# Kernel tuning notes

Measured on AMD Instinct MI355X. Metric: run time of the kernel, lower is better.

## Reference

```python
"""One inference step of a 2-layer hybrid decoder trunk with Hymba-style parallel head groups.

Each layer: sandwich RMSNorm around (i) a token-mixing sub-layer whose single combined input
projection feeds four parallel mixers (multi-scale causal pooling | Conformer convolution module |
chunked causal spatial-gating MLP | short gated convolution), concatenated into one output
projection, and (ii) a dense squared-ReLU MLP. Prompt and sample requests share all weights.

Inputs:
  x_prompt    (BATCH, SEQ, D_MODEL)          positions 0..SEQ-1 (new sequences)
  x_sample    (DEC_BATCH, DEC_SEQ, D_MODEL)  positions PAST_LEN..PAST_LEN+DEC_SEQ-1
  state_pool  (DEPTH, DEC_BATCH, POOL_BUF, GROUP_WIDTH)       last 15 pooling-mixer input rows
  state_conv  (DEPTH, DEC_BATCH, CONV_WIDTH-1, GROUP_WIDTH)   last 30 GLU outputs (depthwise conv input)
  state_short (DEPTH, DEC_BATCH, SHORT_WIDTH-1, GROUP_WIDTH)  last 2 gated rows C*h (short conv input)
  weights with a leading DEPTH axis.
Returns the tuple
  (y_prompt (BATCH, SEQ, D_MODEL),
   y_sample (DEC_BATCH, DEC_SEQ, D_MODEL),
   new_pool_prompt  (DEPTH, BATCH, 15, 256),      new_pool_sample  (DEPTH, DEC_BATCH, 15, 256),
   new_conv_prompt  (DEPTH, BATCH, 30, 256),      new_conv_sample  (DEPTH, DEC_BATCH, 30, 256),
   new_short_prompt (DEPTH, BATCH, 2, 256),       new_short_sample (DEPTH, DEC_BATCH, 2, 256),
   chunk_v_sample   (DEPTH, DEC_BATCH, DEC_SEQ, 256))  normalised v rows opening the new 128-chunk
"""
import jax, jax.numpy as jnp
from jax import lax

D_MODEL = 1024
BATCH = 8
SEQ = 2048
DEPTH = 2
DEC_BATCH = 128
DEC_SEQ = 4
PAST_LEN = 16384

MIX_WIDTH = D_MODEL
N_MIXERS = 4
GROUP_WIDTH = MIX_WIDTH // N_MIXERS
N_SUB = 4
SUB_DIM = GROUP_WIDTH // N_SUB
POOL_WINDOWS = (2, 4, 8, 16)
POOL_BUF = max(POOL_WINDOWS) - 1
CONV_WIDTH = 31
SHORT_WIDTH = 3
CHUNK = 128
D_FF = 4 * D_MODEL
EPS = 1e-6
IN_WIDTH = GROUP_WIDTH * (1 + 2 + 2 + 3)


def rms_norm(x, g):
    xf = x.astype(jnp.float32)
    y = xf * lax.rsqrt(jnp.mean(xf * xf, axis=-1, keepdims=True) + EPS)
    return (y * g.astype(jnp.float32)).astype(x.dtype)


def layer_norm(x, g, b):
    xf = x.astype(jnp.float32)
    mu = jnp.mean(xf, axis=-1, keepdims=True)
    xc = xf - mu
    var = jnp.mean(xc * xc, axis=-1, keepdims=True)
    y = xc * lax.rsqrt(var + EPS) * g.astype(jnp.float32) + b.astype(jnp.float32)
    return y.astype(x.dtype)


def causal_depthwise_conv(x, buf, w):
    """x (B,T,C), buf (B,K-1,C) previous inputs, w (K,C); y[t] = sum_k w[k] * in[t-K+1+k]."""
    ext = jnp.concatenate([buf.astype(x.dtype), x], axis=1)
    k = w.shape[0]
    y = lax.conv_general_dilated(ext, w.astype(ext.dtype)[:, None, :], window_strides=(1,),
                                 padding="VALID", dimension_numbers=("NWC", "WIO", "NWC"),
                                 feature_group_count=x.shape[-1])
    return y, ext[:, ext.shape[1] - (k - 1):]


def pool_mixer(a, buf, pos0, w_pool, scale):
    """Multi-scale trailing mean pooling minus identity, per-group linear map, per-channel scale.
    a (B,T,256), buf (B,15,256), w_pool (4,64,64), scale (256,)."""
    bn, t, _ = a.shape
    p = POOL_BUF
    ext = jnp.concatenate([buf.astype(jnp.float32), a.astype(jnp.float32)], axis=1)
    cs = jnp.concatenate([jnp.zeros((bn, 1, GROUP_WIDTH), jnp.float32),
                          jnp.cumsum(ext, axis=1)], axis=1)
    pos = pos0 + jnp.arange(t)
    cur = ext[:, p:]
    outs = []
    for gi, w in enumerate(POOL_WINDOWS):
        sl = slice(gi * SUB_DIM, (gi + 1) * SUB_DIM)
        win_sum = cs[:, p + 1:p + 1 + t, sl] - cs[:, p + 1 - w:p + 1 - w + t, sl]
        cnt = jnp.minimum(w, pos + 1).astype(jnp.float32)[None, :, None]
        outs.append(win_sum / cnt - cur[..., sl])
    d = jnp.stack(outs, axis=2)
    y = jnp.einsum("btgc,gcd->btgd", d, w_pool.astype(jnp.float32)).reshape(bn, t, GROUP_WIDTH)
    y = y * scale.astype(jnp.float32)
    return y.astype(a.dtype), ext[:, ext.shape[1] - p:].astype(a.dtype)


def conformer_conv(z, buf, conv_w, conv_b, ln_g, ln_b):
    """GLU -> causal depthwise conv (31) -> per-head LayerNorm -> swish. z (B,T,512)."""
    p, gate = jnp.split(z, 2, axis=-1)
    g = p * jax.nn.sigmoid(gate)
    c, new_buf = causal_depthwise_conv(g, buf, conv_w)
    c = c + conv_b
    bn, t, _ = c.shape
    c = layer_norm(c.reshape(bn, t, N_SUB, SUB_DIM), ln_g.reshape(N_SUB, SUB_DIM),
                   ln_b.reshape(N_SUB, SUB_DIM))
    return jax.nn.silu(c).reshape(bn, t, GROUP_WIDTH), new_buf


def chunk_spatial_gating(z, ln_g, ln_b, w_s, b_s):
    """u * (W_s v + b) within 128-aligned chunks, W_s lower-triangular per head. z (B,T,512).
    The first local row is a chunk start (positions 0 and PAST_LEN are multiples of CHUNK)."""
    bn, t, _ = z.shape
    u, v = jnp.split(z, 2, axis=-1)
    v = layer_norm(v.reshape(bn, t, N_SUB, SUB_DIM), ln_g.reshape(N_SUB, SUB_DIM),
                   ln_b.reshape(N_SUB, SUB_DIM))
    n_chunks = -(-t // CHUNK)
    pad = n_chunks * CHUNK - t
    vp = jnp.pad(v, ((0, 0), (0, pad), (0, 0), (0, 0))).reshape(bn, n_chunks, CHUNK, N_SUB, SUB_DIM)
    mask = jnp.tril(jnp.ones((CHUNK, CHUNK), dtype=bool))
    w_causal = jnp.where(mask[None], w_s, jnp.zeros((), w_s.dtype))
    s = jnp.einsum("hts,bnshd->bnthd", w_causal, vp) + jnp.transpose(b_s)[None, None, :, :, None]
    s = s.reshape(bn, n_chunks * CHUNK, N_SUB, SUB_DIM)[:, :t].reshape(bn, t, GROUP_WIDTH)
    return u * s, v.reshape(bn, t, GROUP_WIDTH)


def short_gated_conv(z, buf, w):
    """B * conv3(C * h), z (B,T,768) = [B | C | h]."""
    bg, cg, h = jnp.split(z, 3, axis=-1)
    c, new_buf = causal_depthwise_conv(cg * h, buf, w)
    return bg * c, new_buf


def decoder_layer(x, pos0, pool_buf, conv_buf, short_buf, g_mix_pre, g_mix_post, g_ffn_pre,
                  g_ffn_post, w_in, w_out, w_pool, pool_scale, conv_w, conv_b, conv_ln_g,
                  conv_ln_b, sgu_ln_g, sgu_ln_b, sgu_w, sgu_b, short_w, w_up, w_down):
    gw = GROUP_WIDTH
    h = rms_norm(x, g_mix_pre)
    z = h @ w_in
    y_a, nb_pool = pool_mixer(z[..., :gw], pool_buf, pos0, w_pool, pool_scale)
    y_b, nb_conv = conformer_conv(z[..., gw:3 * gw], conv_buf, conv_w, conv_b, conv_ln_g, conv_ln_b)
    y_c, v_rows = chunk_spatial_gating(z[..., 3 * gw:5 * gw], sgu_ln_g, sgu_ln_b, sgu_w, sgu_b)
    y_d, nb_short = short_gated_conv(z[..., 5 * gw:], short_buf, short_w)
    o = jnp.concatenate([y_a, y_b, y_c, y_d], axis=-1) @ w_out
    x = x + rms_norm(o, g_mix_post)
    f = rms_norm(x, g_ffn_pre)
    f = jnp.square(jax.nn.relu(f @ w_up)) @ w_down
    x = x + rms_norm(f, g_ffn_post)
    return x, nb_pool, nb_conv, nb_short, v_rows


def setup_inputs(seed: int = 0) -> dict:
    key = jax.random.key(seed)
    ks = jax.random.split(key, 24)

    def nrm(k, shape, scale):
        return jax.random.normal(k, shape, jnp.float32) * scale

    return {
        "x_prompt": nrm(ks[0], (BATCH, SEQ, D_MODEL), 1.0),
        "x_sample": nrm(ks[1], (DEC_BATCH, DEC_SEQ, D_MODEL), 1.0),
        "state_pool": nrm(ks[2], (DEPTH, DEC_BATCH, POOL_BUF, GROUP_WIDTH), 1.0),
        "state_conv": nrm(ks[3], (DEPTH, DEC_BATCH, CONV_WIDTH - 1, GROUP_WIDTH), 0.5),
        "state_short": nrm(ks[4], (DEPTH, DEC_BATCH, SHORT_WIDTH - 1, GROUP_WIDTH), 1.0),
        "norm_mix_pre": 1.0 + nrm(ks[5], (DEPTH, D_MODEL), 0.1),
        "norm_mix_post": 1.0 + nrm(ks[6], (DEPTH, D_MODEL), 0.1),
        "norm_ffn_pre": 1.0 + nrm(ks[7], (DEPTH, D_MODEL), 0.1),
        "norm_ffn_post": 1.0 + nrm(ks[8], (DEPTH, D_MODEL), 0.1),
        "w_in": nrm(ks[9], (DEPTH, D_MODEL, IN_WIDTH), D_MODEL ** -0.5),
        "w_out": nrm(ks[10], (DEPTH, MIX_WIDTH, D_MODEL), MIX_WIDTH ** -0.5),
        "w_pool": nrm(ks[11], (DEPTH, N_SUB, SUB_DIM, SUB_DIM), SUB_DIM ** -0.5),
        "pool_scale": 1.0 + nrm(ks[12], (DEPTH, GROUP_WIDTH), 0.1),
        "conv_w": nrm(ks[13], (DEPTH, CONV_WIDTH, GROUP_WIDTH), CONV_WIDTH ** -0.5),
        "conv_b": nrm(ks[14], (DEPTH, GROUP_WIDTH), 0.01),
        "conv_ln_g": 1.0 + nrm(ks[15], (DEPTH, GROUP_WIDTH), 0.1),
        "conv_ln_b": nrm(ks[16], (DEPTH, GROUP_WIDTH), 0.01),
        "sgu_ln_g": 1.0 + nrm(ks[17], (DEPTH, GROUP_WIDTH), 0.1),
        "sgu_ln_b": nrm(ks[18], (DEPTH, GROUP_WIDTH), 0.01),
        "sgu_w": nrm(ks[19], (DEPTH, N_SUB, CHUNK, CHUNK), CHUNK ** -0.5),
        "sgu_b": 1.0 + nrm(ks[20], (DEPTH, N_SUB, CHUNK), 0.1),
        "short_w": nrm(ks[21], (DEPTH, SHORT_WIDTH, GROUP_WIDTH), SHORT_WIDTH ** -0.5),
        "w_ffn_up": nrm(ks[22], (DEPTH, D_MODEL, D_FF), D_MODEL ** -0.5),
        "w_ffn_down": nrm(ks[23], (DEPTH, D_FF, D_MODEL), D_FF ** -0.5),
    }


def reference(x_prompt, x_sample, state_pool, state_conv, state_short, norm_mix_pre,
              norm_mix_post, norm_ffn_pre, norm_ffn_post, w_in, w_out, w_pool, pool_scale,
              conv_w, conv_b, conv_ln_g, conv_ln_b, sgu_ln_g, sgu_ln_b, sgu_w, sgu_b, short_w,
              w_ffn_up, w_ffn_down):
    bp = x_prompt.shape[0]
    yp = x_prompt
    ys = x_sample
    pool_p, pool_s, conv_p, conv_s, short_p, short_s, v_s = [], [], [], [], [], [], []
    for l in range(DEPTH):
        params = (norm_mix_pre[l], norm_mix_post[l], norm_ffn_pre[l], norm_ffn_post[l], w_in[l],
                  w_out[l], w_pool[l], pool_scale[l], conv_w[l], conv_b[l], conv_ln_g[l],
                  conv_ln_b[l], sgu_ln_g[l], sgu_ln_b[l], sgu_w[l], sgu_b[l], short_w[l],
                  w_ffn_up[l], w_ffn_down[l])
        yp, pa, pb, pd, _ = decoder_layer(
            yp, 0,
            jnp.zeros((bp, POOL_BUF, GROUP_WIDTH), yp.dtype),
            jnp.zeros((bp, CONV_WIDTH - 1, GROUP_WIDTH), yp.dtype),
            jnp.zeros((bp, SHORT_WIDTH - 1, GROUP_WIDTH), yp.dtype),
            *params)
        ys, sa, sb, sd, sv = decoder_layer(ys, PAST_LEN, state_pool[l], state_conv[l],
                                           state_short[l], *params)
        pool_p.append(pa); pool_s.append(sa)
        conv_p.append(pb); conv_s.append(sb)
        short_p.append(pd); short_s.append(sd)
        v_s.append(sv)
    return (yp, ys, jnp.stack(pool_p), jnp.stack(pool_s), jnp.stack(conv_p), jnp.stack(conv_s),
            jnp.stack(short_p), jnp.stack(short_s), jnp.stack(v_s))
```

## Files before the change

kernel.hip:

```cpp
#include <hip/hip_runtime.h>
#include <hip/hip_cooperative_groups.h>
#include <cstdio>
#include <cstdint>
namespace pg8 {
#define PG8_LAS __attribute__((address_space(3)))
typedef unsigned short bf16_t;
typedef short bf16x8 __attribute__((ext_vector_type(8)));
typedef float f32x4 __attribute__((ext_vector_type(4)));
typedef unsigned u32x4 __attribute__((ext_vector_type(4)));
constexpr int KPAD = 64;
constexpr int BM = 256, BK = 64, HALF = 128, HTB = HALF * BK * 2  , STAGE_BYTES = 8 * HTB, NXCD = 8, WGM = 8;

__host__ __device__ __forceinline__ int lds_byte(int r, int c) { const int st = (r >> 4) * 2 + (c >> 5), rr = r & 15, cc = c & 31, ob = rr * 64 + cc * 2; return st * 1024 + (ob ^ (((ob >> 9) & 1) << 5)); }
__host__ __device__ __forceinline__ void stage_rc(int b, int& R, int& C) { const int st = b / 1024, sb = b % 1024, swz = sb ^ (((sb >> 9) & 1) << 5); R = (st >> 1) * 16 + swz / 64; C = (st & 1) * 32 + (swz % 64) / 2; }
__host__ __device__ __forceinline__ int perm32(int rho) { const int n = rho >> 4, i = rho & 15; return 8 * (i >> 2) + 4 * n + (i & 3); }

struct Unit { int pm, pn; };
struct Gemm { const bf16_t* A; const bf16_t* Bt; int M, N, K, lda, ldb; };

struct StaticOrder {
    int nM, nN, nwg, G, c;
    __host__ __device__ void init(int M, int N, int G_, int c_) { nM = M / BM; nN = N / BM; nwg = nM * nN; G = G_; c = c_; }
    __host__ __device__ bool next(int i, Unit& u) const {
        const long L = (long)i * G + c; if (L >= nwg) return false;
        int wgid = (int)L; { const int q = nwg / NXCD, r = nwg % NXCD, xcd = wgid % NXCD, off = wgid / NXCD; wgid = (xcd < r ? xcd * (q + 1) : r * (q + 1) + (xcd - r) * q) + off; }
        const int nig = WGM * nN, gid = wgid / nig, fm = gid * WGM, gsz = (nM - fm) < WGM ? (nM - fm) : WGM;
        u.pm = fm + ((wgid % nig) % gsz); u.pn = (wgid % nig) / gsz; return true;
    }
    __device__ __forceinline__ void a_ready(const Unit&) const {}
    __device__ __forceinline__ void done(const Unit&) const {}
};

__device__ __forceinline__ unsigned cvt_pk_bf16(float lo, float hi) { unsigned r; asm volatile("v_cvt_pk_bf16_f32 %0, %1, %2" : "=v"(r) : "v"(lo), "v"(hi)); return r; }
__device__ __forceinline__ float relu_sq(float x) { float r; asm volatile("v_max_f32 %0, 0, %1" : "=v"(r) : "v"(x)); return r * r; }
__device__ __forceinline__ void st16_wt(void* p, u32x4 v) { asm volatile("global_store_dwordx4 %0, %1, off sc1" :: "v"(p), "v"(v) : "memory"); }
template <int ACT  > struct EpiBf16 {
    static constexpr bool PERM = true, AFTER_DRAIN = false;
    bf16_t* O; int ldc;
    __device__ __forceinline__ void operator()(const f32x4 (&acc)[2][2][4][2], const Unit& u, int wr, int wc, int fr, int fq) const {
        const int row0 = u.pm * BM + wr * 64 + fr; const int col0 = u.pn * BM + wc * 32 + 8 * fq;
#pragma unroll
        for (int ai = 0; ai < 2; ++ai)
#pragma unroll
            for (int m = 0; m < 4; ++m) { bf16_t* rowp = O + (size_t)(row0 + ai * HALF + m * 16) * ldc + col0;
#pragma unroll
                for (int bj = 0; bj < 2; ++bj) { f32x4 v0 = acc[ai][bj][m][0], v1 = acc[ai][bj][m][1];
                    if (ACT == 1) {
#pragma unroll
                        for (int e = 0; e < 4; ++e) { v0[e] = relu_sq(v0[e]); v1[e] = relu_sq(v1[e]); } }
                    u32x4 w; w.x = cvt_pk_bf16(v0[0], v0[1]); w.y = cvt_pk_bf16(v0[2], v0[3]); w.z = cvt_pk_bf16(v1[0], v1[1]); w.w = cvt_pk_bf16(v1[2], v1[3]);
                    *(u32x4*)(rowp + bj * HALF) = w; } }
    }
};

template <class Epi, class Sched, bool ALIGN_EPI = false, bool SP2 = false>
__device__ __forceinline__ void gemm_phase(PG8_LAS unsigned char* lds, const Gemm g, const Sched& S, const Epi& E, const int tid) {
    const int wid = __builtin_amdgcn_readfirstlane(tid >> 6), lane = tid & 63, wr = wid >> 2, wc = wid & 3, fr = lane & 15, fq = lane >> 4;
    const int K = g.K, nt = K / BK;
    unsigned voffA[2], voffB[2];
#pragma unroll
    for (int i = 0; i < 2; ++i) { int R, C; stage_rc(tid * 16 + i * 8192, R, C); const int Rb = Epi::PERM ? ((R & ~31) + perm32(R & 31)) : R;
        voffA[i] = (unsigned)(R * g.lda + C) * 2u; voffB[i] = (unsigned)(Rb * g.ldb + C) * 2u; }
    const size_t kstep = (size_t)(BK * 2);
    const size_t hstepA = (size_t)HALF * g.lda * 2, hstepB = (size_t)HALF * g.ldb * 2;
    const size_t tstepA = 2 * hstepA, tstepB = 2 * hstepB;
    const unsigned ldsw = (unsigned)wid * 1024u;
    const int aoff = lds_byte(wr * 64 + fr, fq * 8), boff = lds_byte(wc * 32 + fr, fq * 8);
#define PG8_SA(b, h) (((b) * 2 + (h)) * HTB)
#define PG8_SB(b, h) ((4 + (b) * 2 + (h)) * HTB)
// ... 114 lines not shown
constexpr int DM = 1024, FF = 4096, INW = 2048, GW = 256;
constexpr int ZP = INW + 64;
#ifndef HPAD
#define HPAD 0
#endif
#ifndef WPAD
#define WPAD 0
#endif
#ifndef APAD
#define APAD 0
#endif
constexpr int DP = DM + APAD;
#ifndef OPAD
#define OPAD 0
#endif
constexpr int OP = DM + OPAD;
constexpr int FP = FF + HPAD;
constexpr int MP = 16384, MS = 512, MT = MP + MS;
constexpr int SEQ = 2048, NBP = 8, NSB = 128, ST = 4, DEPTH = 2;
constexpr float EPS = 1e-6f;
constexpr size_t MiB = 1u << 20;
constexpr size_t WS_SGUW = 1 * MiB;
constexpr size_t WS_W = 2 * MiB, W_LAYER = 24 * MiB, W_IN = 0, W_OUT = 9 * MiB / 2, W_UP = 7 * MiB, W_DN = 31 * MiB / 2;
constexpr size_t WS_XN = 50 * MiB, WS_O = 84 * MiB, WS_H = 120 * MiB, WS_Z = 120 * MiB, WS_CAT = 189 * MiB, WS_END = 255 * MiB;
static_assert(WS_Z + (size_t)16896 * ZP * 2 <= WS_CAT && WS_XN + (size_t)16896 * DP * 2 <= WS_O && WS_CAT + (size_t)16896 * DP * 2 <= WS_H + (size_t)16896 * FP * 2 && WS_H + (size_t)16896 * FP * 2 <= WS_END, "d_ws map");
constexpr int LDS_BYTES = 147456;
constexpr int MISC_OFF = LDS_BYTES - 256;
constexpr size_t WS_CTL = 0, CTL_ZERO_BYTES = 128 * 1024;
constexpr int WAVE_SCR = 17408;
constexpr size_t OUT_Y = 0;
constexpr size_t OUT_POOL_P = (size_t)MT * DM;
constexpr size_t OUT_POOL_S = OUT_POOL_P + (size_t)DEPTH * NBP * 15 * GW;
constexpr size_t OUT_CONV_P = OUT_POOL_S + (size_t)DEPTH * NSB * 15 * GW;
constexpr size_t OUT_CONV_S = OUT_CONV_P + (size_t)DEPTH * NBP * 30 * GW;
constexpr size_t OUT_SHORT_P = OUT_CONV_S + (size_t)DEPTH * NSB * 30 * GW;
constexpr size_t OUT_SHORT_S = OUT_SHORT_P + (size_t)DEPTH * NBP * 2 * GW;
constexpr size_t OUT_V_S = OUT_SHORT_S + (size_t)DEPTH * NSB * 2 * GW;
constexpr size_t OUT_END = OUT_V_S + (size_t)DEPTH * NSB * ST * GW;

__device__ __forceinline__ float bf2f(bf16 b) { return __uint_as_float(((unsigned)b) << 16); }
__device__ __forceinline__ unsigned f2bf(float f) { unsigned u = __float_as_uint(f); return (u + 0x7fffu + ((u >> 16) & 1u)) >> 16; }
__device__ __forceinline__ unsigned pk2(float lo, float hi) { return f2bf(lo) | (f2bf(hi) << 16); }
template <int CTRL, int ROWMASK> __device__ __forceinline__ float dpp_get(float v) { return __int_as_float(__builtin_amdgcn_update_dpp(0, __float_as_int(v), CTRL, ROWMASK, 0xF, false)); }
__device__ __forceinline__ float sum8(float v) { v += dpp_get<0xB1, 0xF>(v); v += dpp_get<0x4E, 0xF>(v); v += dpp_get<0x141, 0xF>(v); return v; }
__device__ __forceinline__ float wave_sum(float v) {
    v = sum8(v); v += dpp_get<0x140, 0xF>(v); v += dpp_get<0x142, 0xA>(v); v += dpp_get<0x143, 0xC>(v);
    return __int_as_float(__builtin_amdgcn_readlane(__float_as_int(v), 63));
// ... 34 lines not shown
        v4u o; o.x = pg8::cvt_pk_bf16(s[0 * 33], s[1 * 33]); o.y = pg8::cvt_pk_bf16(s[2 * 33], s[3 * 33]); o.z = pg8::cvt_pk_bf16(s[4 * 33], s[5 * 33]); o.w = pg8::cvt_pk_bf16(s[6 * 33], s[7 * 33]);
        *(v4u*)(d.WT + (size_t)(d.n0 + n) * (d.K + WPAD) + d.k0 + 8 * c) = o; }
    LDS_WAIT();
}
__device__ __forceinline__ void fold_item(const float* __restrict__ W, bf16* __restrict__ WT, const float* __restrict__ wp, const float* __restrict__ ps, LAS float* scr, int item, int lane) {
    const int K = DM, N = DM; const int nblk = N / 32, g = item / nblk, nb = item % nblk, k0 = 64 * g, n0 = 32 * nb;
    LAS float* scr2 = scr + 64 * 33;
#pragma unroll 8
    for (int i = 0; i < 32; ++i) { const int kk = 2 * i + (lane >> 5); scr[kk * 33 + (lane & 31)] = W[(size_t)(k0 + kk) * N + n0 + (lane & 31)] * ps[k0 + kk]; }
    LDS_WAIT();
    const int n = lane & 31;
    for (int i = 0; i < 32; ++i) { const int kk = 2 * i + (lane >> 5); const float* wr = wp + (size_t)(g * 64 + kk) * 64; float a = 0.f;
#pragma unroll 16
        for (int d = 0; d < 64; ++d) a += wr[d] * scr[d * 33 + n];
        scr2[kk * 33 + n] = a; }
    LDS_WAIT();
    const int c = lane & 7;
#pragma unroll
    for (int j = 0; j < 4; ++j) { const int nn = (lane >> 3) + 8 * j; const LAS float* s = scr2 + (8 * c) * 33 + nn;
        v4u o; o.x = pk2(s[0 * 33], s[1 * 33]); o.y = pk2(s[2 * 33], s[3 * 33]); o.z = pk2(s[4 * 33], s[5 * 33]); o.w = pk2(s[6 * 33], s[7 * 33]);
        *(v4u*)(WT + (size_t)(n0 + nn) * (K + WPAD) + k0 + 8 * c) = o; }
    LDS_WAIT();
}
__device__ __forceinline__ void rms_row_to_bf16(const float* __restrict__ xrow, bf16* __restrict__ orow, int lane) {
    const f32x4* xr = (const f32x4*)xrow + lane;
    f32x4 v[4]; float s = 0.f;
#pragma unroll
    for (int j = 0; j < 4; ++j) { v[j] = xr[64 * j]; s += (v[j].x * v[j].x + v[j].y * v[j].y) + (v[j].z * v[j].z + v[j].w * v[j].w); }
    const float rstd = rsqrtf(wave_sum(s) * (1.f / DM) + EPS);
    v2u* o8 = (v2u*)orow + lane;
#pragma unroll
    for (int j = 0; j < 4; ++j) { v2u o; o.x = pk2(v[j].x * rstd, v[j].y * rstd); o.y = pk2(v[j].z * rstd, v[j].w * rstd); o8[64 * j] = o; }
}
struct EwRow { f32x4 x[4]; v2u o[4]; };
__device__ __forceinline__ f32x4 unpack4(const v2u w) { return (f32x4){__uint_as_float(w.x << 16), __uint_as_float(w.x & 0xffff0000u), __uint_as_float(w.y << 16), __uint_as_float(w.y & 0xffff0000u)}; }
__device__ __forceinline__ void ew_load(EwRow& r, const float* __restrict__ xrow32, const bf16* __restrict__ xrow16, bool src16, const bf16* __restrict__ orow, int lane) {
    const v2u* orr = (const v2u*)orow + lane;
    if (src16) { const v2u* xr = (const v2u*)xrow16 + lane;
#pragma unroll
        for (int j = 0; j < 4; ++j) r.x[j] = unpack4(xr[64 * j]); }
    else { const f32x4* xr = (const f32x4*)xrow32 + lane;
#pragma unroll
        for (int j = 0; j < 4; ++j) r.x[j] = xr[64 * j]; }
#pragma unroll
    for (int j = 0; j < 4; ++j) r.o[j] = orr[64 * j];
}
__device__ __forceinline__ void ew_finish(EwRow& r, const f32x4 (&gg)[4], float* __restrict__ Xrow32, bf16* __restrict__ Xrow16, bool dst16, bf16* __restrict__ xnrow, bool write_xn, int lane) {
    f32x4 o[4]; float so = 0.f;
#pragma unroll
    for (int j = 0; j < 4; ++j) { o[j] = unpack4(r.o[j]); so += (o[j].x * o[j].x + o[j].y * o[j].y) + (o[j].z * o[j].z + o[j].w * o[j].w); }
    const float rs = rsqrtf(wave_sum(so) * (1.f / DM) + EPS); float s1 = 0.f;
#pragma unroll
    for (int j = 0; j < 4; ++j) { f32x4 x = r.x[j] + o[j] * rs * gg[j]; r.x[j] = x; s1 += (x.x * x.x + x.y * x.y) + (x.z * x.z + x.w * x.w); }
    if (dst16) { v2u* Xr = (v2u*)Xrow16 + lane;
#pragma unroll
        for (int j = 0; j < 4; ++j) { v2u w; w.x = pg8::cvt_pk_bf16(r.x[j].x, r.x[j].y); w.y = pg8::cvt_pk_bf16(r.x[j].z, r.x[j].w); Xr[64 * j] = w; } }
    else { f32x4* Xr = (f32x4*)Xrow32 + lane;
#pragma unroll
        for (int j = 0; j < 4; ++j) Xr[64 * j] = r.x[j]; }
    if (write_xn) { const float r1 = rsqrtf(wave_sum(s1) * (1.f / DM) + EPS); v2u* o8 = (v2u*)xnrow + lane;
#pragma unroll
        for (int j = 0; j < 4; ++j) { v2u w; w.x = pg8::cvt_pk_bf16(r.x[j].x * r1, r.x[j].y * r1); w.y = pg8::cvt_pk_bf16(r.x[j].z * r1, r.x[j].w * r1); o8[64 * j] = w; } }
}

template <bool SAMPLE>
__device__ __forceinline__ void pool_unit(const bf16* __restrict__ Z, bf16* __restrict__ CAT, const float* __restrict__ state, float* __restrict__ newp,
                                          int seq, int t0, int nrows, int g, int lane) {
    const int c = g * 64 + lane, w = 2 << g;
    const size_t rowbase = SAMPLE ? (size_t)MP + (size_t)seq * ST : (size_t)seq * SEQ;
    const bf16* zc = Z + rowbase * ZP + c;
    const float* st = state + (size_t)seq * 15 * GW + c;
#define POOL_A(e) ((e) >= 0 ? bf2f(zc[(size_t)(e) * ZP]) : (SAMPLE ? st[(15 + (e)) * GW] : 0.f))
    float S = 0.f;
    for (int j = 1; j < w; ++j) S += POOL_A(t0 - j);
#pragma unroll 4
    for (int t = t0; t < t0 + nrows; ++t) {
        const float a = POOL_A(t); S += a;
        const float cnt = SAMPLE ? (float)w : (float)(t + 1 < w ? t + 1 : w);
        CAT[(rowbase + t) * DP + c] = (bf16)f2bf(S / cnt - a);
        const int e = t - w + 1; S -= POOL_A(e);
    }
    const int T = SAMPLE ? ST : SEQ;
    if (t0 + nrows == T) {
        for (int j = 0; j < 15; ++j) { const int e = T - 15 + j; newp[((size_t)seq * 15 + j) * GW + c] = POOL_A(e); }
    }
// ... 284 lines not shown
        if (nloc == 0u) { xcd_barrier_complete(bar, b.x, nloc, nx); b.st[0] = nloc; b.st[1] = nx; }
        const unsigned old = xb_add(&bar[XB_XSUB(b.x)], 1u);
        const unsigned gen = old / nloc;
        if (old + 1u == (gen + 1u) * nloc) {
            __builtin_amdgcn_fence(__ATOMIC_RELEASE, "agent");
            asm volatile("s_waitcnt vmcnt(0)" ::: "memory");
            const unsigned og = xb_add(&bar[XB_TOP], 1u);
            const unsigned tg = og / nx;
            if (og + 1u == (tg + 1u) * nx) xb_add(&bar[XB_TOPGEN], 1u);
            else XB_SPIN(xb_ld(&bar[XB_TOPGEN]) == tg, bar);
            __builtin_amdgcn_fence(__ATOMIC_ACQUIRE, "agent");
            xb_add(&bar[XB_XGEN(b.x)], 1u);
            asm volatile("s_waitcnt vmcnt(0)" ::: "memory");
        } else {
            XB_SPIN(xb_ld(&bar[XB_XGEN(b.x)]) == gen, bar);
            __builtin_amdgcn_fence(__ATOMIC_ACQUIRE, "agent");
            asm volatile("s_waitcnt vmcnt(0)" ::: "memory");
        }
    }
    __syncthreads();
}

template <int NT, int ACT, int K>
__device__ __forceinline__ void small_gemm_tile(LAS unsigned char* lds, const bf16* __restrict__ A, const bf16* __restrict__ Bt, bf16* __restrict__ O, int ldc, int lda, int ldb, int m0, int n0, int tid) {
    constexpr int NC = 16 * NT, KW = K / 8, NCH = KW / 128;
    const int wave = __builtin_amdgcn_readfirstlane(tid >> 6), lane = tid & 63, fr = lane & 15, fq = lane >> 4;
    const bf16* ap = A + (size_t)(m0 + fr) * lda + wave * KW + fq * 8;
    const bf16* bp = Bt + (size_t)(n0 + fr) * ldb + wave * KW + fq * 8;
    f32x4 acc[4][NT];
#pragma unroll
    for (int m = 0; m < 4; ++m)
#pragma unroll
        for (int n = 0; n < NT; ++n) acc[m][n] = (f32x4){0.f, 0.f, 0.f, 0.f};
    if constexpr (NCH == 1) {
        bf16x8 fa[4][4], fb[4][NT];
#pragma unroll
        for (int s_ = 0; s_ < 4; ++s_) {
#pragma unroll
            for (int m = 0; m < 4; ++m) fa[s_][m] = *(const bf16x8*)(ap + (size_t)m * 16 * lda + s_ * 32);
#pragma unroll
            for (int n = 0; n < NT; ++n) fb[s_][n] = *(const bf16x8*)(bp + (size_t)n * 16 * ldb + s_ * 32); }
        __builtin_amdgcn_sched_barrier(0);
#pragma unroll
        for (int s_ = 0; s_ < 4; ++s_)
#pragma unroll
            for (int m = 0; m < 4; ++m)
#pragma unroll
// ... 18 lines not shown
#pragma unroll
                    for (int n = 0; n < NT; ++n) acc[m][n] = __builtin_amdgcn_mfma_f32_16x16x32_bf16(fa[c % 3][s_][m], fb[c % 3][s_][n], acc[m][n], 0, 0, 0);
            __builtin_amdgcn_sched_barrier(0);
        }
#undef SG_LD
    }
    LAS float* P = (LAS float*)lds + wave * (64 * NC);
#pragma unroll
    for (int m = 0; m < 4; ++m)
#pragma unroll
        for (int n = 0; n < NT; ++n)
#pragma unroll
            for (int i = 0; i < 4; ++i) P[(m * 16 + fq * 4 + i) * NC + n * 16 + fr] = acc[m][n][i];
    __syncthreads();
    constexpr int EPT = 64 * NC / 512;
    const int e0 = tid * EPT, row = e0 / NC, col = e0 % NC;
    float r[EPT];
#pragma unroll
    for (int j = 0; j < EPT; ++j) r[j] = 0.f;
#pragma unroll
    for (int w = 0; w < 8; ++w) { const LAS f32x4* q = (const LAS f32x4*)((LAS float*)lds + w * (64 * NC) + e0);
#pragma unroll
        for (int j = 0; j < EPT / 4; ++j) { const f32x4 v = q[j]; r[4 * j] += v[0]; r[4 * j + 1] += v[1]; r[4 * j + 2] += v[2]; r[4 * j + 3] += v[3]; } }
    if (ACT == 1) {
#pragma unroll
        for (int j = 0; j < EPT; ++j) { const float t = fmaxf(r[j], 0.f); r[j] = t * t; } }
    bf16* op = O + (size_t)(m0 + row) * ldc + n0 + col;
    if (EPT == 8) { v4u w; w.x = pk2(r[0], r[1]); w.y = pk2(r[2], r[3]); w.z = pk2(r[4 % EPT], r[5 % EPT]); w.w = pk2(r[6 % EPT], r[7 % EPT]); *(v4u*)op = w; }
    else { v2u w; w.x = pk2(r[0], r[1]); w.y = pk2(r[2], r[3]); *(v2u*)op = w; }
    __syncthreads();
}

#define SMALL_TN(j, ntn) ((((j) >> 8) * 32 + ((j) & 7) * 4 + (((j) >> 3) & 3)))
constexpr int NPH = 15;
#ifndef REP_PRO
#define REP_PRO 1
#endif
#ifndef REP_GEMM
#define REP_GEMM 1
#endif
#ifndef REP_MIX
#define REP_MIX 1
#endif
#ifndef REP_SYNC
#define REP_SYNC 1
#endif
// ... 23 lines not shown
                else if ((r_ -= I_OUT) < I_IN) { d_.W = args.in[9] + (size_t)l_ * DM * INW; d_.WT = (bf16*)(wl_ + W_IN); d_.gk = args.in[5] + (size_t)l_ * DM; d_.K = DM; d_.N = INW; } \
                else if ((r_ -= I_IN) < I_UP) { d_.W = args.in[22] + (size_t)l_ * DM * FF; d_.WT = (bf16*)(wl_ + W_UP); d_.gk = args.in[7] + (size_t)l_ * DM; d_.K = DM; d_.N = FF; } \
                else { r_ -= I_UP; d_.W = args.in[23] + (size_t)l_ * FF * DM; d_.WT = (bf16*)(wl_ + W_DN); d_.gk = nullptr; d_.K = FF; d_.N = DM; } \
                nblk_ = d_.N / 32; d_.k0 = 64 * (r_ / nblk_); d_.n0 = 32 * (r_ % nblk_); } while (0)
            { int it = NGW - 1 - gw;
              if (it < I_ALL) {
                TrDesc dc; TR_DECODE(it, dc);
                float va[32], vb[32];
                tr_load(va, dc, lane);
#pragma unroll 1
                for (;;) {
                    const int itn = it + NGW; const bool more = itn < I_ALL;
                    TrDesc dn; { const int q = more ? itn : it; TR_DECODE(q, dn); }
                    tr_load(vb, dn, lane);
                    tr_store(va, dc, scr, lane);
                    if (!more) break;
#pragma unroll
                    for (int i = 0; i < 32; ++i) va[i] = vb[i];
                    dc = dn; it = itn;
                }
              }
            }
#undef TR_DECODE
            for (int m = gw; m < MT; m += NGW) rms_row_to_bf16(m < MP ? args.in[0] + (size_t)m * DM : args.in[1] + (size_t)(m - MP) * DM, XN + (size_t)m * DP, lane);
            for (int e = bx * (NWAVES * 64) + tid; e < DEPTH * 4 * 128 * 128; e += G * NWAVES * 64) { const int t = (e >> 7) & 127, s = e & 127; SGW[e] = (bf16)(s <= t ? f2bf(args.in[19][e]) : 0u); }
        } else {
            const int l = (ph - 1) / 7, k = (ph - 1) - 7 * l;
            unsigned char* wl = ws + WS_W + (size_t)l * W_LAYER;
            if (k == 0 || k == 2 || k == 5) {
                const bf16* A = (const bf16*)(ws + (k == 0 ? WS_XN : k == 2 ? WS_CAT : WS_H));
                const bf16* Bt = (const bf16*)(wl + (k == 0 ? W_IN : k == 2 ? W_OUT : W_DN));
                bf16* O = (bf16*)(ws + (k == 0 ? WS_Z : WS_O));
                const int N = k == 0 ? INW : DM, K = k == 5 ? FF : DM;
                pg8::Gemm g{A, Bt, MP, N, K, k == 5 ? FP : DP, K + WPAD}; pg8::StaticOrder S; S.init(MP, N, G, bx);
                pg8::EpiBf16<0> E{O, k == 0 ? ZP : OP};
                pg8::gemm_phase<pg8::EpiBf16<0>, pg8::StaticOrder, true, true>(lds, g, S, E, tid);
                if (k == 0) { for (int j = bx; j < (MS / 64) * (INW / 64); j += G) small_gemm_tile<4, 0, DM>(lds, A, Bt, O, ZP, DP, DM + WPAD, MP + ((j >> 5) & 7) * 64, SMALL_TN(j, INW / 64) * 64, tid); }
                else { for (int j = bx; j < (MS / 64) * (DM / 32); j += G) { if (k == 2) small_gemm_tile<2, 0, DM>(lds, A, Bt, O, OP, DP, DM + WPAD, MP + ((j >> 5) & 7) * 64, SMALL_TN(j, DM / 32) * 32, tid); else small_gemm_tile<2, 0, FF>(lds, A, Bt, O, OP, FP, FF + WPAD, MP + ((j >> 5) & 7) * 64, SMALL_TN(j, DM / 32) * 32, tid); } }
            } else if (k == 4) {
                pg8::Gemm g{(const bf16*)(ws + WS_XN), (const bf16*)(wl + W_UP), MP, FF, DM, DP, DM + WPAD}; pg8::StaticOrder S; S.init(MP, FF, G, bx);
                pg8::EpiBf16<1> E{(bf16*)(ws + WS_H), FP};
                pg8::gemm_phase<pg8::EpiBf16<1>, pg8::StaticOrder, true, true>(lds, g, S, E, tid);
                for (int j = bx; j < (MS / 64) * (FF / 64); j += G) small_gemm_tile<4, 1, DM>(lds, (const bf16*)(ws + WS_XN), (const bf16*)(wl + W_UP), (bf16*)(ws + WS_H), FP, DP, DM + WPAD, MP + ((j >> 5) & 7) * 64, SMALL_TN(j, FF / 64) * 64, tid);
            } else if (k == 1) {
                const int vcu = (G % 8 == 0) ? (bx % 8) * (G / 8) + bx / 8 : bx; const int gw = vcu * NWAVES + wave, NGW = G * NWAVES;
                LAS float* scr = (LAS float*)(lds + wave * WAVE_SCR);
                const bf16* ZB = (const bf16*)(ws + WS_Z); bf16* CAT = (bf16*)(ws + WS_CAT); const bf16* SGW = (const bf16*)(ws + WS_SGUW) + (size_t)l * 4 * 128 * 128;
                float* out = args.out;
                constexpr int NU_SGU = 512, NU_CONV = 2048, NU_SEG = 1024, NU_SMP = 2048, NU = NU_SGU + NU_CONV + 2 * NU_SEG + NU_SMP;
#pragma unroll 1
                for (int ui = 0; ; ++ui) {
                    int u;
                    if (NGW != 2048) { u = ui * NGW + gw; if (u >= NU) break; }
                    else { if (ui >= 4) break;
                        if (gw < 512) { if (ui == 0) u = gw; else if (ui == 1) u = NU_SGU + 1536 + gw; else break; }
                        else { const int g5 = gw - 512; if (ui == 0) u = NU_SGU + g5; else { const int sidx = (ui - 1) * 1536 + g5; if (sidx >= 2 * NU_SEG + NU_SMP) break; u = NU_SGU + NU_CONV + sidx; } } }
                    int lane = tid & 63; asm volatile("" : "+v"(lane));
                    if (u < NU_SGU) { sgu_unit(ZB, CAT, SGW, args.in[17] + (size_t)l * GW, args.in[18] + (size_t)l * GW, args.in[20] + (size_t)l * 4 * 128, u >> 2, u & 3, (LAS bf16*)scr, lane); continue; }
                    int r = u - NU_SGU;
                    if (r < NU_CONV) { const int seg = r >> 2, h = r & 3, seq = seg >> 6, t0 = (seg & 63) * 32;
                        conv_unit_p(ZB, CAT, out + OUT_CONV_P + (size_t)l * NBP * 30 * GW, args.in[13] + (size_t)l * 31 * GW, args.in[14] + (size_t)l * GW, args.in[15] + (size_t)l * GW, args.in[16] + (size_t)l * GW, seq, t0, h, scr, lane);
                        continue; }
                    r -= NU_CONV;
                    if (r < 2 * NU_SEG) { const int ty = r / NU_SEG, q = r % NU_SEG, seg = q >> 2, h = q & 3, seq = seg >> 5, t0 = (seg & 31) * 64;
                        if (ty == 0) { float* np = out + OUT_POOL_P + (size_t)l * NBP * 15 * GW;
                            if (h == 0) pool_unit_p<2>(ZB, CAT, np, seq, t0, h, lane); else if (h == 1) pool_unit_p<4>(ZB, CAT, np, seq, t0, h, lane);
                            else if (h == 2) pool_unit_p<8>(ZB, CAT, np, seq, t0, h, lane); else pool_unit_p<16>(ZB, CAT, np, seq, t0, h, lane); }
                        else short_unit_p(ZB, CAT, out + OUT_SHORT_P + (size_t)l * NBP * 2 * GW, args.in[21] + (size_t)l * 3 * GW, seq, t0, h, lane);
                        continue; }
                    r -= 2 * NU_SEG;
                    { const int ty = r >> 9, q = r & 511, seq = q >> 2, h = q & 3;
                        if (ty == 0) conv_unit<true>(ZB, CAT, args.in[3] + (size_t)l * NSB * 30 * GW, out + OUT_CONV_S + (size_t)l * NSB * 30 * GW, args.in[13] + (size_t)l * 31 * GW, args.in[14] + (size_t)l * GW, args.in[15] + (size_t)l * GW, args.in[16] + (size_t)l * GW, seq, 0, ST, h, scr, lane);
                        else if (ty == 1) pool_unit<true>(ZB, CAT, args.in[2] + (size_t)l * NSB * 15 * GW, out + OUT_POOL_S + (size_t)l * NSB * 15 * GW, seq, 0, ST, h, lane);
                        else if (ty == 2) short_unit<true>(ZB, CAT, args.in[4] + (size_t)l * NSB * 2 * GW, out + OUT_SHORT_S + (size_t)l * NSB * 2 * GW, args.in[21] + (size_t)l * 3 * GW, seq, 0, ST, h, lane);
                        else sgu_sample_unit(ZB, CAT, args.in[19] + (size_t)l * 4 * 128 * 128, args.in[17] + (size_t)l * GW, args.in[18] + (size_t)l * GW, args.in[20] + (size_t)l * 4 * 128, out + OUT_V_S + (size_t)l * NSB * ST * GW, seq, h, lane); }
                }
            } else {
                const int vcu = (G % 8 == 0) ? (bx % 8) * (G / 8) + bx / 8 : bx; const int gw = vcu * NWAVES + wave, NGW = G * NWAVES;
                const float* g = args.in[k == 3 ? 6 : 8] + (size_t)l * DM;
                float* X = args.out; const bf16* OB = (const bf16*)(ws + WS_O); bf16* XN = (bf16*)(ws + WS_XN);
                const bool from_input = (l == 0 && k == 3), write_xn = !(l == DEPTH - 1 && k == 6);
                f32x4 gg[4];
#pragma unroll
                for (int j = 0; j < 4; ++j) gg[j] = ((const f32x4*)g + lane)[64 * j];
                const int m_lo = 0;
#define EW_X32(m) ((m) < MP ? args.in[0] + (size_t)(m) * DM : args.in[1] + (size_t)((m) - MP) * DM)
                bf16* X16 = (bf16*)args.out;
                const bool dst16 = write_xn;
#pragma unroll 1
                for (int m = m_lo + gw; m < MT; m += 2 * NGW) {
                    const int m2 = m + NGW; const bool two = m2 < MT;
                    EwRow ra, rb;
                    ew_load(ra, EW_X32(m), X16 + (size_t)m * 2 * DM, !from_input, OB + (size_t)m * OP, lane);
                    { const int mc = two ? m2 : m; ew_load(rb, EW_X32(mc), X16 + (size_t)mc * 2 * DM, !from_input, OB + (size_t)mc * OP, lane); }
                    ew_finish(ra, gg, X + (size_t)m * DM, X16 + (size_t)m * 2 * DM, dst16, XN + (size_t)m * DP, write_xn, lane);
                    if (two) ew_finish(rb, gg, X + (size_t)m2 * DM, X16 + (size_t)m2 * 2 * DM, dst16, XN + (size_t)m2 * DP, write_xn, lane);
                }
#undef EW_X32
            }
        }
        ++ph;
        if (ph < args.ph_hi) {
            if (args.ph_lo < 0) cg::this_grid().sync();
            else { XcdBarrier b; b.bar = (unsigned*)(args.ws + WS_CTL); b.x = xb_xcc_id(); b.st = (volatile LAS unsigned*)(lds + MISC_OFF) + 8; xcd_barrier(b); }
        }
    }
}

#ifndef MK_N_LAUNCHES
#define MK_N_LAUNCHES 1
#endif
extern "C" void kernel_launch(void* const* d_in, const int* in_sizes, int n_in, void* d_out, int out_size, void* d_ws, size_t ws_size, hipStream_t stream) {
    static int grid = 0;
    if (grid == 0) {
        if (n_in != 24 || (size_t)out_size != OUT_END || ws_size < WS_END) { fprintf(stderr, "kernel_launch: unexpected shapes (n_in %d out %d ws %zu)\n", n_in, out_size, ws_size); grid = -1; return; }
        int dev = 0, cus = 0, per_cu = 0;
        if (hipGetDevice(&dev) != hipSuccess || hipDeviceGetAttribute(&cus, hipDeviceAttributeMultiprocessorCount, dev) != hipSuccess) { grid = -1; return; }
        if (hipFuncSetAttribute((const void*)hybrid_fwd, hipFuncAttributeMaxDynamicSharedMemorySize, LDS_BYTES) != hipSuccess) { fprintf(stderr, "kernel_launch: hipFuncSetAttribute failed\n"); grid = -1; return; }
        if (hipOccupancyMaxActiveBlocksPerMultiprocessor(&per_cu, (const void*)hybrid_fwd, NWAVES * 64, LDS_BYTES) != hipSuccess || per_cu < 1) per_cu = 1;
// ... 18 lines not shown
```

Before: 1.094 ms.

## Fold RMSNorm row scale into GEMM epilogues instead of writing normalized activations

Instead of writing a separate normalized bf16 copy of the activations (XN) before each in-projection and FFN-up GEMM, the elementwise phases now store only the per-row rstd and the GEMMs read the un-normalized bf16 residual stream directly, scaling accumulators by rstd in the epilogue. This removes one full activation write and a separate buffer read per norm. The trade-off is that rounding to bf16 now happens before normalization, which changes numerics slightly. The first phase now writes the raw input cast to bf16 into the output buffer, and the residual loads always read that bf16 copy.

```diff
diff --git a/kernel.hip b/kernel.hip
--- a/kernel.hip
+++ b/kernel.hip
@@ -36,15 +36,15 @@
 __device__ __forceinline__ void st16_wt(void* p, u32x4 v) { asm volatile("global_store_dwordx4 %0, %1, off sc1" :: "v"(p), "v"(v) : "memory"); }
 template <int ACT  > struct EpiBf16 {
     static constexpr bool PERM = true, AFTER_DRAIN = false;
-    bf16_t* O; int ldc;
+    bf16_t* O; int ldc; const float* rs;
     __device__ __forceinline__ void operator()(const f32x4 (&acc)[2][2][4][2], const Unit& u, int wr, int wc, int fr, int fq) const {
         const int row0 = u.pm * BM + wr * 64 + fr; const int col0 = u.pn * BM + wc * 32 + 8 * fq;
 #pragma unroll
         for (int ai = 0; ai < 2; ++ai)
 #pragma unroll
-            for (int m = 0; m < 4; ++m) { bf16_t* rowp = O + (size_t)(row0 + ai * HALF + m * 16) * ldc + col0;
-#pragma unroll
-                for (int bj = 0; bj < 2; ++bj) { f32x4 v0 = acc[ai][bj][m][0], v1 = acc[ai][bj][m][1];
+            for (int m = 0; m < 4; ++m) { bf16_t* rowp = O + (size_t)(row0 + ai * HALF + m * 16) * ldc + col0; const float sc = rs ? rs[row0 + ai * HALF + m * 16] : 1.f;
+#pragma unroll
+                for (int bj = 0; bj < 2; ++bj) { f32x4 v0 = acc[ai][bj][m][0] * sc, v1 = acc[ai][bj][m][1] * sc;
                     if (ACT == 1) {
 #pragma unroll
                         for (int e = 0; e < 4; ++e) { v0[e] = relu_sq(v0[e]); v1[e] = relu_sq(v1[e]); } }
@@ -205,7 +205,7 @@
 constexpr size_t MiB = 1u << 20;
 constexpr size_t WS_SGUW = 1 * MiB;
 constexpr size_t WS_W = 2 * MiB, W_LAYER = 24 * MiB, W_IN = 0, W_OUT = 9 * MiB / 2, W_UP = 7 * MiB, W_DN = 31 * MiB / 2;
-constexpr size_t WS_XN = 50 * MiB, WS_O = 84 * MiB, WS_H = 120 * MiB, WS_Z = 120 * MiB, WS_CAT = 189 * MiB, WS_END = 255 * MiB;
+constexpr size_t WS_XN = 50 * MiB, WS_O = 84 * MiB, WS_H = 120 * MiB, WS_Z = 120 * MiB, WS_CAT = 189 * MiB, WS_RS = 254 * MiB  , WS_END = 255 * MiB;
 static_assert(WS_Z + (size_t)16896 * ZP * 2 <= WS_CAT && WS_XN + (size_t)16896 * DP * 2 <= WS_O && WS_CAT + (size_t)16896 * DP * 2 <= WS_H + (size_t)16896 * FP * 2 && WS_H + (size_t)16896 * FP * 2 <= WS_END, "d_ws map");
 constexpr int LDS_BYTES = 147456;
 constexpr int MISC_OFF = LDS_BYTES - 256;
@@ -286,15 +286,16 @@
         *(v4u*)(WT + (size_t)(n0 + nn) * (K + WPAD) + k0 + 8 * c) = o; }
     LDS_WAIT();
 }
-__device__ __forceinline__ void rms_row_to_bf16(const float* __restrict__ xrow, bf16* __restrict__ orow, int lane) {
+__device__ __forceinline__ void rms_row_to_bf16(const float* __restrict__ xrow, bf16* __restrict__ orow, float* __restrict__ rsp, int lane) {
     const f32x4* xr = (const f32x4*)xrow + lane;
     f32x4 v[4]; float s = 0.f;
 #pragma unroll
     for (int j = 0; j < 4; ++j) { v[j] = xr[64 * j]; s += (v[j].x * v[j].x + v[j].y * v[j].y) + (v[j].z * v[j].z + v[j].w * v[j].w); }
     const float rstd = rsqrtf(wave_sum(s) * (1.f / DM) + EPS);
+    if (lane == 0) *rsp = rstd;
     v2u* o8 = (v2u*)orow + lane;
 #pragma unroll
-    for (int j = 0; j < 4; ++j) { v2u o; o.x = pk2(v[j].x * rstd, v[j].y * rstd); o.y = pk2(v[j].z * rstd, v[j].w * rstd); o8[64 * j] = o; }
+    for (int j = 0; j < 4; ++j) { v2u o; o.x = pg8::cvt_pk_bf16(v[j].x, v[j].y); o.y = pg8::cvt_pk_bf16(v[j].z, v[j].w); o8[64 * j] = o; }
 }
 struct EwRow { f32x4 x[4]; v2u o[4]; };
 __device__ __forceinline__ f32x4 unpack4(const v2u w) { return (f32x4){__uint_as_float(w.x << 16), __uint_as_float(w.x & 0xffff0000u), __uint_as_float(w.y << 16), __uint_as_float(w.y & 0xffff0000u)}; }
@@ -309,7 +310,7 @@
 #pragma unroll
     for (int j = 0; j < 4; ++j) r.o[j] = orr[64 * j];
 }
-__device__ __forceinline__ void ew_finish(EwRow& r, const f32x4 (&gg)[4], float* __restrict__ Xrow32, bf16* __restrict__ Xrow16, bool dst16, bf16* __restrict__ xnrow, bool write_xn, int lane) {
+__device__ __forceinline__ void ew_finish(EwRow& r, const f32x4 (&gg)[4], float* __restrict__ Xrow32, bf16* __restrict__ Xrow16, bool dst16, float* __restrict__ rsp, bool write_xn, int lane) {
     f32x4 o[4]; float so = 0.f;
 #pragma unroll
     for (int j = 0; j < 4; ++j) { o[j] = unpack4(r.o[j]); so += (o[j].x * o[j].x + o[j].y * o[j].y) + (o[j].z * o[j].z + o[j].w * o[j].w); }
@@ -322,9 +323,7 @@
     else { f32x4* Xr = (f32x4*)Xrow32 + lane;
 #pragma unroll
         for (int j = 0; j < 4; ++j) Xr[64 * j] = r.x[j]; }
-    if (write_xn) { const float r1 = rsqrtf(wave_sum(s1) * (1.f / DM) + EPS); v2u* o8 = (v2u*)xnrow + lane;
-#pragma unroll
-        for (int j = 0; j < 4; ++j) { v2u w; w.x = pg8::cvt_pk_bf16(r.x[j].x * r1, r.x[j].y * r1); w.y = pg8::cvt_pk_bf16(r.x[j].z * r1, r.x[j].w * r1); o8[64 * j] = w; } }
+    if (write_xn) { const float r1 = rsqrtf(wave_sum(s1) * (1.f / DM) + EPS); if (lane == 0) *rsp = r1; }
 }
 
 template <bool SAMPLE>
@@ -655,7 +654,7 @@
 }
 
 template <int NT, int ACT, int K>
-__device__ __forceinline__ void small_gemm_tile(LAS unsigned char* lds, const bf16* __restrict__ A, const bf16* __restrict__ Bt, bf16* __restrict__ O, int ldc, int lda, int ldb, int m0, int n0, int tid) {
+__device__ __forceinline__ void small_gemm_tile(LAS unsigned char* lds, const bf16* __restrict__ A, const bf16* __restrict__ Bt, bf16* __restrict__ O, int ldc, int lda, int ldb, const float* __restrict__ rs, int m0, int n0, int tid) {
     constexpr int NC = 16 * NT, KW = K / 8, NCH = KW / 128;
     const int wave = __builtin_amdgcn_readfirstlane(tid >> 6), lane = tid & 63, fr = lane & 15, fq = lane >> 4;
     const bf16* ap = A + (size_t)(m0 + fr) * lda + wave * KW + fq * 8;
@@ -720,6 +719,9 @@
     for (int w = 0; w < 8; ++w) { const LAS f32x4* q = (const LAS f32x4*)((LAS float*)lds + w * (64 * NC) + e0);
 #pragma unroll
         for (int j = 0; j < EPT / 4; ++j) { const f32x4 v = q[j]; r[4 * j] += v[0]; r[4 * j + 1] += v[1]; r[4 * j + 2] += v[2]; r[4 * j + 3] += v[3]; } }
+    if (rs) { const float sc = rs[m0 + row];
+#pragma unroll
+        for (int j = 0; j < EPT; ++j) r[j] *= sc; }
     if (ACT == 1) {
 #pragma unroll
         for (int j = 0; j < EPT; ++j) { const float t = fmaxf(r[j], 0.f); r[j] = t * t; } }
@@ -789,26 +791,26 @@
               }
             }
 #undef TR_DECODE
-            for (int m = gw; m < MT; m += NGW) rms_row_to_bf16(m < MP ? args.in[0] + (size_t)m * DM : args.in[1] + (size_t)(m - MP) * DM, XN + (size_t)m * DP, lane);
+            for (int m = gw; m < MT; m += NGW) rms_row_to_bf16(m < MP ? args.in[0] + (size_t)m * DM : args.in[1] + (size_t)(m - MP) * DM, (bf16*)args.out + (size_t)m * 2 * DM, (float*)(ws + WS_RS) + m, lane);
             for (int e = bx * (NWAVES * 64) + tid; e < DEPTH * 4 * 128 * 128; e += G * NWAVES * 64) { const int t = (e >> 7) & 127, s = e & 127; SGW[e] = (bf16)(s <= t ? f2bf(args.in[19][e]) : 0u); }
         } else {
             const int l = (ph - 1) / 7, k = (ph - 1) - 7 * l;
             unsigned char* wl = ws + WS_W + (size_t)l * W_LAYER;
             if (k == 0 || k == 2 || k == 5) {
-                const bf16* A = (const bf16*)(ws + (k == 0 ? WS_XN : k == 2 ? WS_CAT : WS_H));
+                const bf16* A = k == 0 ? (const bf16*)args.out : (const bf16*)(ws + (k == 2 ? WS_CAT : WS_H));
                 const bf16* Bt = (const bf16*)(wl + (k == 0 ? W_IN : k == 2 ? W_OUT : W_DN));
                 bf16* O = (bf16*)(ws + (k == 0 ? WS_Z : WS_O));
                 const int N = k == 0 ? INW : DM, K = k == 5 ? FF : DM;
-                pg8::Gemm g{A, Bt, MP, N, K, k == 5 ? FP : DP, K + WPAD}; pg8::StaticOrder S; S.init(MP, N, G, bx);
-                pg8::EpiBf16<0> E{O, k == 0 ? ZP : OP};
+                pg8::Gemm g{A, Bt, MP, N, K, k == 5 ? FP : k == 0 ? 2 * DM : DP, K + WPAD}; pg8::StaticOrder S; S.init(MP, N, G, bx);
+                pg8::EpiBf16<0> E{O, k == 0 ? ZP : OP, k == 0 ? (const float*)(ws + WS_RS) : nullptr};
                 pg8::gemm_phase<pg8::EpiBf16<0>, pg8::StaticOrder, true, true>(lds, g, S, E, tid);
-                if (k == 0) { for (int j = bx; j < (MS / 64) * (INW / 64); j += G) small_gemm_tile<4, 0, DM>(lds, A, Bt, O, ZP, DP, DM + WPAD, MP + ((j >> 5) & 7) * 64, SMALL_TN(j, INW / 64) * 64, tid); }
-                else { for (int j = bx; j < (MS / 64) * (DM / 32); j += G) { if (k == 2) small_gemm_tile<2, 0, DM>(lds, A, Bt, O, OP, DP, DM + WPAD, MP + ((j >> 5) & 7) * 64, SMALL_TN(j, DM / 32) * 32, tid); else small_gemm_tile<2, 0, FF>(lds, A, Bt, O, OP, FP, FF + WPAD, MP + ((j >> 5) & 7) * 64, SMALL_TN(j, DM / 32) * 32, tid); } }
+                if (k == 0) { for (int j = bx; j < (MS / 64) * (INW / 64); j += G) small_gemm_tile<4, 0, DM>(lds, A, Bt, O, ZP, 2 * DM, DM + WPAD, (const float*)(ws + WS_RS), MP + ((j >> 5) & 7) * 64, SMALL_TN(j, INW / 64) * 64, tid); }
+                else { for (int j = bx; j < (MS / 64) * (DM / 32); j += G) { if (k == 2) small_gemm_tile<2, 0, DM>(lds, A, Bt, O, OP, DP, DM + WPAD, nullptr, MP + ((j >> 5) & 7) * 64, SMALL_TN(j, DM / 32) * 32, tid); else small_gemm_tile<2, 0, FF>(lds, A, Bt, O, OP, FP, FF + WPAD, nullptr, MP + ((j >> 5) & 7) * 64, SMALL_TN(j, DM / 32) * 32, tid); } }
             } else if (k == 4) {
-                pg8::Gemm g{(const bf16*)(ws + WS_XN), (const bf16*)(wl + W_UP), MP, FF, DM, DP, DM + WPAD}; pg8::StaticOrder S; S.init(MP, FF, G, bx);
-                pg8::EpiBf16<1> E{(bf16*)(ws + WS_H), FP};
+                pg8::Gemm g{(const bf16*)args.out, (const bf16*)(wl + W_UP), MP, FF, DM, 2 * DM, DM + WPAD}; pg8::StaticOrder S; S.init(MP, FF, G, bx);
+                pg8::EpiBf16<1> E{(bf16*)(ws + WS_H), FP, (const float*)(ws + WS_RS)};
                 pg8::gemm_phase<pg8::EpiBf16<1>, pg8::StaticOrder, true, true>(lds, g, S, E, tid);
-                for (int j = bx; j < (MS / 64) * (FF / 64); j += G) small_gemm_tile<4, 1, DM>(lds, (const bf16*)(ws + WS_XN), (const bf16*)(wl + W_UP), (bf16*)(ws + WS_H), FP, DP, DM + WPAD, MP + ((j >> 5) & 7) * 64, SMALL_TN(j, FF / 64) * 64, tid);
+                for (int j = bx; j < (MS / 64) * (FF / 64); j += G) small_gemm_tile<4, 1, DM>(lds, (const bf16*)args.out, (const bf16*)(wl + W_UP), (bf16*)(ws + WS_H), FP, 2 * DM, DM + WPAD, (const float*)(ws + WS_RS), MP + ((j >> 5) & 7) * 64, SMALL_TN(j, FF / 64) * 64, tid);
             } else if (k == 1) {
                 const int vcu = (G % 8 == 0) ? (bx % 8) * (G / 8) + bx / 8 : bx; const int gw = vcu * NWAVES + wave, NGW = G * NWAVES;
                 LAS float* scr = (LAS float*)(lds + wave * WAVE_SCR);
@@ -845,7 +847,7 @@
             } else {
                 const int vcu = (G % 8 == 0) ? (bx % 8) * (G / 8) + bx / 8 : bx; const int gw = vcu * NWAVES + wave, NGW = G * NWAVES;
                 const float* g = args.in[k == 3 ? 6 : 8] + (size_t)l * DM;
-                float* X = args.out; const bf16* OB = (const bf16*)(ws + WS_O); bf16* XN = (bf16*)(ws + WS_XN);
+                float* X = args.out; const bf16* OB = (const bf16*)(ws + WS_O); float* RS = (float*)(ws + WS_RS);
                 const bool from_input = (l == 0 && k == 3), write_xn = !(l == DEPTH - 1 && k == 6);
                 f32x4 gg[4];
 #pragma unroll
@@ -858,10 +860,10 @@
                 for (int m = m_lo + gw; m < MT; m += 2 * NGW) {
                     const int m2 = m + NGW; const bool two = m2 < MT;
                     EwRow ra, rb;
-                    ew_load(ra, EW_X32(m), X16 + (size_t)m * 2 * DM, !from_input, OB + (size_t)m * OP, lane);
-                    { const int mc = two ? m2 : m; ew_load(rb, EW_X32(mc), X16 + (size_t)mc * 2 * DM, !from_input, OB + (size_t)mc * OP, lane); }
-                    ew_finish(ra, gg, X + (size_t)m * DM, X16 + (size_t)m * 2 * DM, dst16, XN + (size_t)m * DP, write_xn, lane);
-                    if (two) ew_finish(rb, gg, X + (size_t)m2 * DM, X16 + (size_t)m2 * 2 * DM, dst16, XN + (size_t)m2 * DP, write_xn, lane);
+                    ew_load(ra, nullptr, X16 + (size_t)m * 2 * DM, true, OB + (size_t)m * OP, lane);
+                    { const int mc = two ? m2 : m; ew_load(rb, nullptr, X16 + (size_t)mc * 2 * DM, true, OB + (size_t)mc * OP, lane); }
+                    ew_finish(ra, gg, X + (size_t)m * DM, X16 + (size_t)m * 2 * DM, dst16, RS + m, write_xn, lane);
+                    if (two) ew_finish(rb, gg, X + (size_t)m2 * DM, X16 + (size_t)m2 * 2 * DM, dst16, RS + m2, write_xn, lane);
                 }
 #undef EW_X32
             }
```

Result: faster. 1.055 ms (-3.5%).
